# Optimization experiments

Hardware: AMD Instinct MI355X
Metric: run time of the kernel (lower is better)

## Reference

```python
import jax
import jax.numpy as jnp
from jax import lax

D_MODEL = 1024
BATCH = 2
SEQ = 8192
DEPTH = 2

GRID_W = 64
CTX_LEN = 256
HEAD_DIM = 64
A_HEADS = 8
A_KV_HEADS = 2
A_WINDOW = 128
A_BLOCK = 128
B_HEADS = 8
NA_ROWS = 8
NA_COLS = 16
QA_W = A_HEADS * HEAD_DIM
KVA_W = A_KV_HEADS * HEAD_DIM
QKVB_W = B_HEADS * HEAD_DIM
EVEN_SPLITS = (QA_W, QA_W + KVA_W, QA_W + 2 * KVA_W, QA_W + 2 * KVA_W + QKVB_W, QA_W + 2 * KVA_W + 2 * QKVB_W)
EVEN_IN = QA_W + 2 * KVA_W + 3 * QKVB_W
EVEN_OUT = (A_HEADS + B_HEADS) * HEAD_DIM
C_HEADS = 16
C_Q_RANK = 384
C_KV_RANK = 256
C_NOPE = 64
C_ROPE = 32
C_V = 64
C_IN = C_Q_RANK + C_KV_RANK + C_ROPE
C_OUT = C_HEADS * C_V
Q_BLOCK = 128
D_FF = 4 * D_MODEL
N_EVEN = (DEPTH + 1) // 2
N_ODD = DEPTH // 2
ROPE_THETA = 10000.0
NORM_EPS = 1e-6
NEG_INF = -1e30


def rms_norm(x, g):
    xf = x.astype(jnp.float32)
    y = xf * lax.rsqrt(jnp.mean(xf * xf, axis=-1, keepdims=True) + NORM_EPS)
    return (y * g.astype(jnp.float32)).astype(x.dtype)


def modulate(h, shift, scale):
    return h * (1 + scale) + shift


def adaln(cond, w, b):
    m = jax.nn.silu(cond) @ w + b
    return jnp.split(m[:, None, :], 6, axis=-1)


def rope_1d(x, pos):
    half = x.shape[-1] // 2
    inv = ROPE_THETA ** (-jnp.arange(half, dtype=jnp.float32) / half)
    ang = pos.astype(jnp.float32)[:, None] * inv[None, :]
    cos, sin = jnp.cos(ang)[:, None, :], jnp.sin(ang)[:, None, :]
    x1, x2 = x[..., :half], x[..., half:]
    return jnp.concatenate([x1 * cos - x2 * sin, x1 * sin + x2 * cos], axis=-1).astype(x.dtype)


def rope_2d(x, row, col):
    half = x.shape[-1] // 2
    return jnp.concatenate([rope_1d(x[..., :half], row), rope_1d(x[..., half:], col)], axis=-1)


def squared_relu_mlp(h, w1, w2):
    return jnp.square(jax.nn.relu(h @ w1)) @ w2


def ctx_self_attention(q, k, v, scale, sink=None):
    bsz, n, hq, dq = q.shape
    g = k.shape[2]
    r = hq // g
    qg = q.reshape(bsz, n, g, r, dq)
    s = jnp.einsum('bqgrd,bkgd->bgrqk', qg, k, preferred_element_type=jnp.float32) * scale
    if sink is not None:
        sk = jnp.broadcast_to(sink.astype(jnp.float32).reshape(g, r)[None, :, :, None, None], (bsz, g, r, n, 1))
        s = jnp.concatenate([s, sk], axis=-1)
    p = jax.nn.softmax(s, axis=-1)[..., :n].astype(v.dtype)
    o = jnp.einsum('bgrqk,bkgd->bqgrd', p, v)
    return o.reshape(bsz, n, hq * v.shape[-1])


def window_attention(q, k, v, kc, vc, sink):
    bsz, seq, hq, d = q.shape
    g = k.shape[2]
    r = hq // g
    nb = seq // A_BLOCK
    qb = q.reshape(bsz, nb, A_BLOCK, g, r, d)

    def band(t):
        tb = jnp.pad(t.reshape(bsz, nb, A_BLOCK, g, d), ((0, 0), (1, 1), (0, 0), (0, 0), (0, 0)))
        return jnp.concatenate([tb[:, :-2], tb[:, 1:-1], tb[:, 2:]], axis=2)

    kb, vb = band(k), band(v)
    qpos = jnp.arange(seq).reshape(nb, A_BLOCK)
    kpos = (jnp.arange(nb)[:, None] - 1) * A_BLOCK + jnp.arange(3 * A_BLOCK)[None, :]
    valid = ((kpos[:, None, :] >= 0) & (kpos[:, None, :] < seq)
             & (jnp.abs(qpos[:, :, None] - kpos[:, None, :]) <= A_WINDOW))
    scale = d ** -0.5
    s_loc = jnp.einsum('bnqgrd,bnkgd->bngrqk', qb, kb, preferred_element_type=jnp.float32) * scale
    s_loc = jnp.where(valid[None, :, None, None], s_loc, NEG_INF)
    s_ctx = jnp.einsum('bnqgrd,bcgd->bngrqc', qb, kc, preferred_element_type=jnp.float32) * scale
    s_sink = jnp.broadcast_to(sink.astype(jnp.float32).reshape(g, r)[None, None, :, :, None, None],
                              (bsz, nb, g, r, A_BLOCK, 1))
    p = jax.nn.softmax(jnp.concatenate([s_loc, s_ctx, s_sink], axis=-1), axis=-1).astype(v.dtype)
    nloc = 3 * A_BLOCK
    nctx = kc.shape[1]
    o = (jnp.einsum('bngrqk,bnkgd->bnqgrd', p[..., :nloc], vb)
         + jnp.einsum('bngrqc,bcgd->bnqgrd', p[..., nloc:nloc + nctx], vc))
    return o.reshape(bsz, seq, hq * d)


def neighbourhood_attention(q, k, v, kc, vc, rpb, rows_n):
    bsz, _, h, d = q.shape
    kh = min(NA_ROWS, rows_n)
    r = jnp.arange(rows_n)
    row_idx = jnp.clip(r - kh // 2, 0, rows_n - kh)[:, None] + jnp.arange(kh)[None, :]
    cq = jnp.arange(GRID_W)
    c0 = jnp.clip(cq - NA_COLS // 2, 0, GRID_W - NA_COLS)
    col_ok = (cq[None, :] >= c0[:, None]) & (cq[None, :] < c0[:, None] + NA_COLS)
    dri = row_idx - r[:, None] + NA_ROWS - 1
    dci = jnp.clip(cq[None, :] - cq[:, None], 1 - NA_COLS, NA_COLS - 1) + NA_COLS - 1
    bias = rpb.astype(jnp.float32)[:, dri[:, None, :, None], dci[None, :, None, :]]
    bias = jnp.moveaxis(bias, 0, 1)
    qg = q.reshape(bsz, rows_n, GRID_W, h, d)
    kg = k.reshape(bsz, rows_n, GRID_W, h, d)[:, row_idx]
    vg = v.reshape(bsz, rows_n, GRID_W, h, d)[:, row_idx]
    scale = d ** -0.5
    s_loc = jnp.einsum('brqhd,brikhd->brhqik', qg, kg, preferred_element_type=jnp.float32) * scale + bias[None]
    s_loc = jnp.where(col_ok[:, None, :], s_loc, NEG_INF).reshape(bsz, rows_n, h, GRID_W, kh * GRID_W)
    s_ctx = jnp.einsum('brqhd,bchd->brhqc', qg, kc, preferred_element_type=jnp.float32) * scale
    p = jax.nn.softmax(jnp.concatenate([s_loc, s_ctx], axis=-1), axis=-1).astype(v.dtype)
    nloc = kh * GRID_W
    p_loc = p[..., :nloc].reshape(bsz, rows_n, h, GRID_W, kh, GRID_W)
    o = jnp.einsum('brhqik,brikhd->brqhd', p_loc, vg) + jnp.einsum('brhqc,bchd->brqhd', p[..., nloc:], vc)
    return o.reshape(bsz, rows_n * GRID_W, h * d)


def blockwise_dense_attention(q, k, v, kc, vc, scale):
    bsz, seq, h, dq = q.shape
    nb = seq // Q_BLOCK
    kall = jnp.concatenate([kc, k], axis=1)
    vall = jnp.concatenate([vc, v], axis=1)
    qb = jnp.moveaxis(q.reshape(bsz, nb, Q_BLOCK, h, dq), 1, 0)

    def one_block(qblk):
        s = jnp.einsum('bqhd,bkhd->bhqk', qblk, kall, preferred_element_type=jnp.float32) * scale
        p = jax.nn.softmax(s, axis=-1).astype(vall.dtype)
        return jnp.einsum('bhqk,bkhd->bqhd', p, vall)

    o = lax.map(one_block, qb)
    return jnp.moveaxis(o, 0, 1).reshape(bsz, seq, h * v.shape[-1])


def even_mixer(h_lat, h_ctx, row, col, rows_n, w_in, w_out, a_qn, a_kn, a_sink, b_qn, b_kn, b_rpb, need_ctx_out):
    def heads(hh):
        bsz, n, _ = hh.shape
        qa, ka, va, qb, kb, vb = jnp.split(hh @ w_in, EVEN_SPLITS, axis=-1)
        qa = rms_norm(qa.reshape(bsz, n, A_HEADS, HEAD_DIM), a_qn)
        ka = rms_norm(ka.reshape(bsz, n, A_KV_HEADS, HEAD_DIM), a_kn)
        va = va.reshape(bsz, n, A_KV_HEADS, HEAD_DIM)
        qb = rms_norm(qb.reshape(bsz, n, B_HEADS, HEAD_DIM), b_qn)
        kb = rms_norm(kb.reshape(bsz, n, B_HEADS, HEAD_DIM), b_kn)
        vb = vb.reshape(bsz, n, B_HEADS, HEAD_DIM)
        return qa, ka, va, qb, kb, vb

    qa, ka, va, qb, kb, vb = heads(h_lat)
    qa_c, ka_c, va_c, qb_c, kb_c, vb_c = heads(h_ctx)
    qa = rope_2d(qa, row, col)
    ka = rope_2d(ka, row, col)
    o_a = window_attention(qa, ka, va, ka_c, va_c, a_sink)
    o_b = neighbourhood_attention(qb, kb, vb, kb_c, vb_c, b_rpb, rows_n)
    y_lat = jnp.concatenate([o_a, o_b], axis=-1) @ w_out
    y_ctx = None
    if need_ctx_out:
        scale = HEAD_DIM ** -0.5
        oa_c = ctx_self_attention(qa_c, ka_c, va_c, scale, a_sink)
        ob_c = ctx_self_attention(qb_c, kb_c, vb_c, scale)
        y_ctx = jnp.concatenate([oa_c, ob_c], axis=-1) @ w_out
    return y_lat, y_ctx


def mla_project(hh, w_in, qa_norm, kva_norm, w_uq, w_ukv, qn_nope, qn_rope, kn_nope, kn_rope):
    bsz, n, _ = hh.shape
    cq, ckv, kr = jnp.split(hh @ w_in, (C_Q_RANK, C_Q_RANK + C_KV_RANK), axis=-1)
    q = (rms_norm(cq, qa_norm) @ w_uq).reshape(bsz, n, C_HEADS, C_NOPE + C_ROPE)
    kv = (rms_norm(ckv, kva_norm) @ w_ukv).reshape(bsz, n, C_HEADS, C_NOPE + C_V)
    q_nope = rms_norm(q[..., :C_NOPE], qn_nope)
    q_rope = rms_norm(q[..., C_NOPE:], qn_rope)
    k_nope = rms_norm(kv[..., :C_NOPE], kn_nope)
    v = kv[..., C_NOPE:]
    k_rope = rms_norm(kr[:, :, None, :], kn_rope)
    return q_nope, q_rope, k_nope, k_rope, v


def odd_mixer(h_lat, h_ctx, row, col, w_in, qa_norm, kva_norm, w_uq, w_ukv,
              qn_nope, qn_rope, kn_nope, kn_rope, w_out, need_ctx_out):
    q_nope, q_rope, k_nope, k_rope, v = mla_project(h_lat, w_in, qa_norm, kva_norm, w_uq, w_ukv,
                                                    qn_nope, qn_rope, kn_nope, kn_rope)
    q = jnp.concatenate([q_nope, rope_2d(q_rope, row, col)], axis=-1)
    k_rope = rope_2d(k_rope, row, col)
    k = jnp.concatenate([k_nope, jnp.broadcast_to(k_rope, k_nope.shape[:-1] + (C_ROPE,))], axis=-1)
    qc_nope, qc_rope, kc_nope, kc_rope, vc = mla_project(h_ctx, w_in, qa_norm, kva_norm, w_uq, w_ukv,
                                                         qn_nope, qn_rope, kn_nope, kn_rope)
    kc = jnp.concatenate([kc_nope, jnp.broadcast_to(kc_rope, kc_nope.shape[:-1] + (C_ROPE,))], axis=-1)
    scale = (C_NOPE + C_ROPE) ** -0.5
    y_lat = blockwise_dense_attention(q, k, v, kc, vc, scale) @ w_out
    y_ctx = None
    if need_ctx_out:
        qc = jnp.concatenate([qc_nope, qc_rope], axis=-1)
        y_ctx = ctx_self_attention(qc, kc, vc, scale) @ w_out
    return y_lat, y_ctx


def setup_inputs(seed: int = 0) -> dict:
    key = jax.random.key(seed)
    ks = jax.random.split(key, 32)
    f32 = jnp.float32

    def nrm(k, shape, fan_in):
        return jax.random.normal(k, shape, f32) * fan_in ** -0.5

    def gain(k, shape):
        return 1.0 + 0.05 * jax.random.normal(k, shape, f32)

    return {
        'x': jax.random.normal(ks[0], (BATCH, SEQ, D_MODEL), f32),
        'c': jax.random.normal(ks[1], (BATCH, D_MODEL), f32),
        'ctx': jax.random.normal(ks[2], (BATCH, CTX_LEN, D_MODEL), f32),
        'c_ctx': jax.random.normal(ks[3], (D_MODEL,), f32),
        'ada_w': nrm(ks[4], (DEPTH, D_MODEL, 6 * D_MODEL), D_MODEL),
        'ada_b': 0.02 * jax.random.normal(ks[5], (DEPTH, 6 * D_MODEL), f32),
        'norm_mix': gain(ks[6], (DEPTH, D_MODEL)),
        'norm_mlp': gain(ks[7], (DEPTH, D_MODEL)),
        'mlp_w1': nrm(ks[8], (DEPTH, D_MODEL, D_FF), D_MODEL),
        'mlp_w2': nrm(ks[9], (DEPTH, D_FF, D_MODEL), D_FF),
        'e_w_in': nrm(ks[10], (N_EVEN, D_MODEL, EVEN_IN), D_MODEL),
# ... rest of the reference not shown
```

## Files before the change

### kernel.hip

```cpp
#include <hip/hip_runtime.h>
#include <cstdio>
#include <cstdint>
namespace pg8 {
#define PG8_LAS __attribute__((address_space(3)))
typedef unsigned short bf16_t;
typedef short bf16x8 __attribute__((ext_vector_type(8)));
typedef float f32x4 __attribute__((ext_vector_type(4)));
typedef unsigned u32x4 __attribute__((ext_vector_type(4)));
typedef unsigned u32x2 __attribute__((ext_vector_type(2)));
typedef unsigned u32x6 __attribute__((ext_vector_type(6)));
typedef unsigned u32x16 __attribute__((ext_vector_type(16)));
typedef __bf16 bf16x32 __attribute__((ext_vector_type(32)));
constexpr int BM = 256, BK = 64, HALF = 128, HTB = HALF * BK * 2  , STAGE_BYTES = 8 * HTB, NXCD = 8, WGM = 8;

__host__ __device__ __forceinline__ int lds_byte(int r, int c) { const int st = (r >> 4) * 2 + (c >> 5), rr = r & 15, cc = c & 31, ob = rr * 64 + cc * 2; return st * 1024 + (ob ^ (((ob >> 9) & 1) << 5)); }
__host__ __device__ __forceinline__ void stage_rc(int b, int& R, int& C) { const int st = b / 1024, sb = b % 1024, swz = sb ^ (((sb >> 9) & 1) << 5); R = (st >> 1) * 16 + swz / 64; C = (st & 1) * 32 + (swz % 64) / 2; }
__host__ __device__ __forceinline__ int perm32(int rho) { const int n = rho >> 4, i = rho & 15; return 8 * (i >> 2) + 4 * n + (i & 3); }

struct Unit { int pm, pn, kinfo; };
struct Gemm { const bf16_t* A; const bf16_t* Bt; int M, N, K; int mx = 0; };

struct StaticOrder {
    int nM, nN, nwg, G, c, ntK;
    int xtiles, xsh;
// ... 1074 lines not shown
        __builtin_amdgcn_s_sleep(1);
        if ((++sp & 255u) == 0u) { if (xb_ld(&bar[XB_TMO])) break; if (sp > XB_SPIN_CAP) { atomicAdd(&bar[XB_TMO], 1u); break; } }
    }
    nloc = mine > 0u ? mine : 1u; nx = cnt > 0u ? cnt : 1u;
}

__device__ __forceinline__ void xcd_barrier(const XcdBarrier& b) {
    asm volatile("s_waitcnt vmcnt(0)" ::: "memory");
    __syncthreads();
    if (threadIdx.x == 0) {
        unsigned* bar = b.bar;
        __builtin_amdgcn_s_waitcnt(0);
        unsigned nloc = b.st[0], nx = b.st[1];
        if (nloc == 0u) { xcd_barrier_complete(bar, b.x, nloc, nx); b.st[0] = nloc; b.st[1] = nx; }
        const unsigned old = xb_add(&bar[XB_XSUB(b.x)], 1u);
        const unsigned gen = old / nloc;
        if (old + 1u == (gen + 1u) * nloc) {
            __builtin_amdgcn_fence(__ATOMIC_RELEASE, "agent");
            asm volatile("s_waitcnt vmcnt(0)" ::: "memory");
            const unsigned og = xb_add(&bar[XB_TOP], 1u);
            const unsigned tg = og / nx;
            if (og + 1u == (tg + 1u) * nx) xb_add(&bar[XB_TOPGEN], 1u);
            else XB_SPIN(xb_ld(&bar[XB_TOPGEN]) == tg, bar);
            __builtin_amdgcn_fence(__ATOMIC_ACQUIRE, "agent");
            xb_add(&bar[XB_XGEN(b.x)], 1u);
            asm volatile("s_waitcnt vmcnt(0)" ::: "memory");
        } else {
            XB_SPIN(xb_ld(&bar[XB_XGEN(b.x)]) == gen, bar);
            __builtin_amdgcn_fence(__ATOMIC_ACQUIRE, "agent");
            asm volatile("s_waitcnt vmcnt(0)" ::: "memory");
        }
    }
    __syncthreads();
}


template <int K> __device__ __forceinline__ const float* ldarg() {
    auto ka = __builtin_amdgcn_kernarg_segment_ptr();
    const __attribute__((address_space(1))) float* p; asm volatile("s_load_dwordx2 %0, %1, %2\n\ts_waitcnt lgkmcnt(0)" : "=s"(p) : "s"(ka), "i"(K * 8) : "memory"); return (const float*)p;
}
#define ARG(k) (ldarg<k>())
#define ARG_OUT ((float*)ldarg<28>())
#define ARG_WS ((unsigned char*)ldarg<29>())
struct Frame {
    LAS unsigned char* lds;
    volatile LAS unsigned* MISC;
    gu32* ctl;
    int tid, lane, wave;
    int vcu, G, bx;
    float* out; unsigned char* ws;
};
__device__ __forceinline__ float shx(float v, int mask, int lane) { return __builtin_bit_cast(float, __builtin_amdgcn_ds_bpermute((lane ^ mask) << 2, __builtin_bit_cast(int, v))); }
__device__ __forceinline__ float wave_sum(float v, int lane) {
#pragma unroll
    for (int o = 1; o < 64; o <<= 1) v += shx(v, o, lane);
    return v;
}
__device__ __forceinline__ unsigned pk4f8(float a, float b, float c, float d) { int w = 0; w = __builtin_amdgcn_cvt_pk_fp8_f32(a, b, w, false); w = __builtin_amdgcn_cvt_pk_fp8_f32(c, d, w, true); return (unsigned)w; }
__device__ __forceinline__ void p0_transpose_item(const float* W, int K, int N, bf16* WT, int pmode, LAS float* scr, int item, int lane, bool f8 = false) {
    const int nblk = N / 32, kb = item / nblk, nb = item % nblk, k0 = 64 * kb, n0 = 32 * nb;
    int r0 = n0;
    if (pmode == 1) { const int h = n0 / 96, d = n0 % 96; r0 = d < 64 ? h * 64 + d : 1024 + h * 32 + (d - 64); }
    else if (pmode == 2) { const int h = n0 / 128, d = n0 % 128; r0 = d < 64 ? h * 64 + d : 1024 + h * 64 + (d - 64); }
#pragma unroll 8
    for (int i = 0; i < 32; ++i) { const int kk = 2 * i + (lane >> 5); scr[kk * 33 + (lane & 31)] = W[(size_t)(k0 + kk) * N + n0 + (lane & 31)]; }
    LDS_WAIT(); asm volatile("" ::: "memory");
    const int c = lane & 7;
#pragma unroll
    for (int j = 0; j < 4; ++j) { const int n = (lane >> 3) + 8 * j; const LAS float* s = scr + (8 * c) * 33 + n;
        if (f8) {
            v2u o; o.x = pk4f8(s[0 * 33] * 32.f, s[1 * 33] * 32.f, s[2 * 33] * 32.f, s[3 * 33] * 32.f); o.y = pk4f8(s[4 * 33] * 32.f, s[5 * 33] * 32.f, s[6 * 33] * 32.f, s[7 * 33] * 32.f);
            *(GAS v2u*)((unsigned char*)WT + (size_t)(r0 + n) * K + k0 + 8 * c) = o; continue; }
        v4u o; o.x = pk2(s[0 * 33], s[1 * 33]); o.y = pk2(s[2 * 33], s[3 * 33]); o.z = pk2(s[4 * 33], s[5 * 33]); o.w = pk2(s[6 * 33], s[7 * 33]);
        *(GAS v4u*)(WT + (size_t)(r0 + n) * K + k0 + 8 * c) = o; }
    LDS_WAIT(); asm volatile("" ::: "memory");
}
__device__ __forceinline__ float silu_f(float v) { return v / (1.f + __expf(-v)); }

__device__ __forceinline__ void p0_prologue(Frame& F) {
    LAS float* scr = (LAS float*)(F.lds + RING_OFF + F.wave * 16384);
    const float* c = ARG(1); const float* cctx = ARG(3);
    if (F.wave >= 5) {
        for (int it = F.vcu * 3 + (F.wave - 5); it < 2 * 24 * ADA_KS; it += F.G * 3) {
            const int l = it / (24 * ADA_KS), rem = it % (24 * ADA_KS), cg = rem / ADA_KS, ks = rem % ADA_KS;
            const float* W = ARG(4) + (size_t)l * DM * 6144 + cg * 256 + 4 * F.lane;
            f32x4 a0 = {0.f, 0.f, 0.f, 0.f}, a1 = a0, a2 = a0;
            const int kbeg = ks * (DM / ADA_KS);
#pragma unroll 8
            for (int k = kbeg; k < kbeg + DM / ADA_KS; ++k) {
                const f32x4 w = *(const GAS f32x4*)(W + (size_t)k * 6144);
                const float s0 = silu_f(c[k]), s1 = silu_f(c[DM + k]), s2 = silu_f(cctx[k]);
                a0 += w * s0; a1 += w * s1; a2 += w * s2;
            }
            float* P = (float*)(F.ws + WS_MODP) + ((size_t)(ks * 2 + l) * 3) * 6144 + cg * 256 + 4 * F.lane;
            *(GAS f32x4*)(P) = a0; *(GAS f32x4*)(P + 6144) = a1; *(GAS f32x4*)(P + 2 * 6144) = a2;
        }
    } else {
        const int gw = F.vcu * 5 + F.wave, NGW = F.G * 5;
        constexpr int I_QKV = 16 * 72, I_O = 16 * 32, I_1 = 16 * 128, I_2 = 64 * 32, I_IN = 16 * 21, I_UQ = 6 * 48, I_UKV = 4 * 64;
        constexpr int NITEMS = I_QKV + I_O + 2 * I_1 + 2 * I_2 + I_IN + I_UQ + I_UKV + I_O;
        for (int it = gw; it < NITEMS; it += NGW) {
            int r = it;
            if (r < I_QKV) { p0_transpose_item(ARG(10), DM, NQKV, (bf16*)(F.ws + WS_WQKV), 0, scr, r, F.lane, true); continue; } r -= I_QKV;
            if (r < I_O) { p0_transpose_item(ARG(11), DM, DM, (bf16*)(F.ws + WS_WO0), 0, scr, r, F.lane); continue; } r -= I_O;
            if (r < I_1) { p0_transpose_item(ARG(8), DM, FF, (bf16*)(F.ws + WS_W1_0), 0, scr, r, F.lane); continue; } r -= I_1;
            if (r < I_1) { p0_transpose_item(ARG(8) + (size_t)DM * FF, DM, FF, (bf16*)(F.ws + WS_W1_1), 0, scr, r, F.lane); continue; } r -= I_1;
            if (r < I_2) { p0_transpose_item(ARG(9), FF, DM, (bf16*)(F.ws + WS_W2_0), 0, scr, r, F.lane); continue; } r -= I_2;
            if (r < I_2) { p0_transpose_item(ARG(9) + (size_t)DM * FF, FF, DM, (bf16*)(F.ws + WS_W2_1), 0, scr, r, F.lane); continue; } r -= I_2;
            if (r < I_IN) { p0_transpose_item(ARG(18), DM, 672, (bf16*)(F.ws + WS_WIN), 0, scr, r, F.lane); continue; } r -= I_IN;
            if (r < I_UQ) { p0_transpose_item(ARG(21), 384, NUQ, (bf16*)(F.ws + WS_WUQ), 1, scr, r, F.lane); continue; } r -= I_UQ;
            if (r < I_UKV) { p0_transpose_item(ARG(22), 256, NUKV, (bf16*)(F.ws + WS_WUKV), 2, scr, r, F.lane); continue; } r -= I_UKV;
            p0_transpose_item(ARG(27), DM, DM, (bf16*)(F.ws + WS_WO1), 0, scr, r, F.lane);
        }
    }
    if (F.bx == 1 % F.G) {
        float* rt = (float*)(F.ws + WS_ROPE);
        for (int e = F.tid; e < 128 * 16; e += NWAVES * 64) { const int pos = e >> 4, i = e & 15; const float inv = exp2f(-(float)i * (13.287712379549449f / 16.f));
            float x = (float)pos * inv * 0.15915494309189535f; x -= rintf(x); const float c_ = __builtin_amdgcn_cosf(x), s_ = __builtin_amdgcn_sinf(x); rt[e] = c_; rt[2048 + e] = s_; ((unsigned*)(F.ws + WS_ROPEP))[e] = pk2(c_, s_); }
        for (int e = F.tid; e < 128 * 8; e += NWAVES * 64) { const int pos = e >> 3, i = e & 7; const float inv = exp2f(-(float)i * (13.287712379549449f / 8.f));
            float x = (float)pos * inv * 0.15915494309189535f; x -= rintf(x); const float c_ = __builtin_amdgcn_cosf(x), s_ = __builtin_amdgcn_sinf(x); rt[4096 + e] = c_; rt[5120 + e] = s_; ((unsigned*)(F.ws + WS_ROPEP))[2048 + e] = pk2(c_, s_); }
    }
    if (F.bx == 3 % F.G && F.tid < 64) {
        float* hp = (float*)(F.ws + WS_HPAR); const int i = F.tid;
        hp[i] = ARG(12)[i]; hp[64 + i] = ARG(13)[i]; hp[128 + i] = ARG(15)[i]; hp[192 + i] = ARG(16)[i]; hp[256 + i] = ARG(23)[i]; hp[320 + i] = ARG(24)[i & 31]; hp[384 + i] = ARG(25)[i];
        float a = fabsf(ARG(23)[i]), b_ = fabsf(ARG(25)[i]), c_ = fabsf(ARG(24)[i & 31]), d_ = fabsf(ARG(26)[i & 31]);
#pragma unroll
        for (int o_ = 1; o_ < 64; o_ <<= 1) { a = fmaxf(a, shx(a, o_, i)); b_ = fmaxf(b_, shx(b_, o_, i)); c_ = fmaxf(c_, shx(c_, o_, i)); d_ = fmaxf(d_, shx(d_, o_, i)); }
        const float bound = (64.f * a * b_ + 32.f * c_ * d_) * (0.10206207261596575f * 1.4426950408889634f);
        if (i == 0) hp[448] = (bound < 64.f && fmaxf(fmaxf(a, b_), fmaxf(c_, d_)) < 3.f) ? 1.f : 0.f;
        { float a2 = fabsf(ARG(12)[i]), b2 = fabsf(ARG(13)[i]), c2 = fabsf(ARG(15)[i]), d2 = fabsf(ARG(16)[i]), e2 = 0.f, f2 = fabsf(ARG(14)[i & 7]);
          for (int j = i; j < 8 * 465; j += 64) e2 = fmaxf(e2, fabsf(ARG(17)[j]));
#pragma unroll
          for (int o_ = 1; o_ < 64; o_ <<= 1) { a2 = fmaxf(a2, shx(a2, o_, i)); b2 = fmaxf(b2, shx(b2, o_, i)); c2 = fmaxf(c2, shx(c2, o_, i)); d2 = fmaxf(d2, shx(d2, o_, i)); e2 = fmaxf(e2, shx(e2, o_, i)); f2 = fmaxf(f2, shx(f2, o_, i)); }
          const float bound0 = fmaxf(fmaxf(8.f * a2 * b2, 8.f * c2 * d2 + e2), f2) * 1.4426950408889634f;
          if (i == 0) hp[449] = (bound0 < 64.f && fmaxf(fmaxf(a2, b2), fmaxf(c2, d2)) < 3.f) ? 1.f : 0.f; }
    }
    if (F.bx == 2 % F.G) {
        GAS v4u* z = (GAS v4u*)((bf16*)(F.ws + WS_WIN) + (size_t)672 * DM);
        unsigned zz = 0u; asm volatile("" : "+v"(zz));
        for (int e = F.tid; e < 96 * DM / 8; e += NWAVES * 64) z[e] = (v4u){zz, zz, zz, zz};
    }
}

__device__ __forceinline__ void norm_phase(Frame& F, const float* src_lat, const float* src_ctx, int nrows, const float* gw_, int layer, int which  , bool from_partials, const float* parts = nullptr, int nparts = 0, bool lat_bf16 = false, bool xn_fp8 = false) {
    LAS float* gl = (LAS float*)(F.lds + RING_OFF); LAS float* scl = gl + 1024; LAS float* shl = scl + 3 * 1024;
    const float* modp = (const float*)(F.ws + WS_MODP); const float* mod = (const float*)(F.ws + WS_MOD); const float* ada_b = ARG(5);
    const int offsh = which * 3072, offsc = which * 3072 + 1024;
    for (int i = F.tid; i < 1024; i += NWAVES * 64) {
        gl[i] = gw_[i];
#pragma unroll
        for (int cnd = 0; cnd < 3; ++cnd) {
            float sh, sc;
            if (from_partials) { sh = ada_b[layer * 6144 + offsh + i]; sc = ada_b[layer * 6144 + offsc + i];
                float ph[ADA_KS], pc[ADA_KS];
#pragma unroll
                for (int ks = 0; ks < ADA_KS; ++ks) { const float* p = modp + ((size_t)(ks * 2 + layer) * 3 + cnd) * 6144; ph[ks] = p[offsh + i]; pc[ks] = p[offsc + i]; }
#pragma unroll
                for (int ks = 0; ks < ADA_KS; ++ks) { sh += ph[ks]; sc += pc[ks]; } }
            else { sh = mod[(layer * 3 + cnd) * 6144 + offsh + i]; sc = mod[(layer * 3 + cnd) * 6144 + offsc + i]; }
            scl[cnd * 1024 + i] = 1.f + sc; shl[cnd * 1024 + i] = sh;
        }
    }
    if (from_partials) {
        float* modw = (float*)(F.ws + WS_MOD);
        for (int e = F.vcu * (NWAVES * 64) + F.tid; e < 2 * 3 * 6144; e += F.G * NWAVES * 64) {
            const int l = e / (3 * 6144), rem = e % (3 * 6144), cnd = rem / 6144, col = rem % 6144;
            float v = ada_b[l * 6144 + col];
            float pv[ADA_KS];
#pragma unroll
            for (int ks = 0; ks < ADA_KS; ++ks) pv[ks] = modp[((size_t)(ks * 2 + l) * 3 + cnd) * 6144 + col];
#pragma unroll
            for (int ks = 0; ks < ADA_KS; ++ks) v += pv[ks];
            modw[e] = v;
        }
    }
    __syncthreads();
    bf16* XN = (bf16*)(F.ws + WS_XN);
    const int gw = F.vcu * NWAVES + F.wave, NGW = F.G * NWAVES;
    for (int m = gw; m < nrows; m += NGW) {
        const float* xrow = m < ML ? src_lat + (size_t)m * DM : src_ctx + (size_t)(m - ML) * DM;
        const int cnd = m < SEQ ? 0 : (m < ML ? 1 : 2);
        const GAS f32x4* xr = (const GAS f32x4*)xrow + F.lane;
        f32x4 v[4]; float s = 0.f;
        if (lat_bf16 && m < ML) {
// ... 41 lines not shown

__device__ __forceinline__ void unpack8(const v4u w, float (&x)[8]) { x[0] = bflo(w.x); x[1] = bfhi(w.x); x[2] = bflo(w.y); x[3] = bfhi(w.y); x[4] = bflo(w.z); x[5] = bfhi(w.z); x[6] = bflo(w.w); x[7] = bfhi(w.w); }
__device__ __forceinline__ v4u pack8(const float (&x)[8]) { v4u w; w.x = pk2(x[0], x[1]); w.y = pk2(x[2], x[3]); w.z = pk2(x[4], x[5]); w.w = pk2(x[6], x[7]); return w; }

__device__ __forceinline__ void qknorm_phase(Frame& F) {
    bf16* QKV = (bf16*)(F.ws + WS_QKV);
    const float* rt = (const float*)(F.ws + WS_ROPE);
    const float* nw[4] = {ARG(12), ARG(13), ARG(15), ARG(16)};
    const float qscale = 0.125f * att::LOG2E;
    const int gw = F.vcu * NWAVES + F.wave, NGW = F.G * NWAVES;
    const int lane = F.lane, grp = lane >> 3, l8 = lane & 7;
    for (int m = gw; m < MR; m += NGW) {
        const bool lat = m < ML; const int t = m & (SEQ - 1); const int prow = t >> 6, pcol = t & 63;
        GAS v4u* rowp = (GAS v4u*)(QKV + (size_t)m * NQKV);
#pragma unroll
        for (int pass = 0; pass < 4; ++pass) {
            int type;
            if (pass == 0) type = 1; else if (pass == 1) type = grp < 2 ? 2 : (grp < 4 ? 0 : 3); else if (pass == 2) type = grp < 4 ? 3 : 4; else type = grp < 4 ? 4 : 0;
            const v4u w = rowp[pass * 64 + lane];
            float x[8]; unpack8(w, x);
            float ss = 0.f;
#pragma unroll
            for (int j = 0; j < 8; ++j) ss += x[j] * x[j];
            ss += shx(ss, 1, F.lane); ss += shx(ss, 2, F.lane); ss += shx(ss, 4, F.lane);
            const float rstd = 1.f / sqrtf(ss * (1.f / 64.f) + NORM_EPS);
            const float* g = type == 1 ? nw[0] : (type == 2 ? nw[1] : (type == 3 ? nw[2] : nw[3]));
            const f32x4 g0 = *(const GAS f32x4*)(g + l8 * 8), g1 = *(const GAS f32x4*)(g + l8 * 8 + 4);
            x[0] *= rstd * g0.x; x[1] *= rstd * g0.y; x[2] *= rstd * g0.z; x[3] *= rstd * g0.w; x[4] *= rstd * g1.x; x[5] *= rstd * g1.y; x[6] *= rstd * g1.z; x[7] *= rstd * g1.w;
            float px[8];
#pragma unroll
            for (int j = 0; j < 8; ++j) px[j] = shx(x[j], 2, F.lane);
            if (lat && (type == 1 || type == 2)) {
                const int pos = (l8 & 4) ? pcol : prow; const float* cs = rt + pos * 16 + (l8 & 1) * 8;
                const f32x4 c0 = *(const GAS f32x4*)(cs), c1 = *(const GAS f32x4*)(cs + 4), s0 = *(const GAS f32x4*)(cs + 2048), s1 = *(const GAS f32x4*)(cs + 2052);
                const float cc[8] = {c0.x, c0.y, c0.z, c0.w, c1.x, c1.y, c1.z, c1.w}, sn[8] = {s0.x, s0.y, s0.z, s0.w, s1.x, s1.y, s1.z, s1.w};
                const float sgn = (l8 & 2) ? 1.f : -1.f;
#pragma unroll
                for (int j = 0; j < 8; ++j) x[j] = x[j] * cc[j] + sgn * px[j] * sn[j];
            }
            if (type == 1 || type == 3) {
#pragma unroll
                for (int j = 0; j < 8; ++j) x[j] *= qscale;
            }
            if (type != 0) rowp[pass * 64 + lane] = pack8(x);
        }
    }
}

__device__ __forceinline__ void cnorm_phase(Frame& F) {
    const bf16* CQKV = (const bf16*)(F.ws + WS_CQKV); bf16* CQN = (bf16*)(F.ws + WS_CQN); bf16* CKVN = (bf16*)(F.ws + WS_CKVN); bf16* KR = (bf16*)(F.ws + WS_KR);
    const float* rt = (const float*)(F.ws + WS_ROPE) + 4096;
    const float* gq = ARG(19); const float* gkv = ARG(20); const float* gkr = ARG(26);
    const int gw = F.vcu * NWAVES + F.wave, NGW = F.G * NWAVES; const int lane = F.lane;
    for (int m = gw; m < MR; m += NGW) {
        const bool lat = m < ML; const int t = m & (SEQ - 1); const int prow = t >> 6, pcol = t & 63;
        const GAS v4u* rowp = (const GAS v4u*)(CQKV + (size_t)m * NCIN);
        const v4u w0 = rowp[lane]; v4u w1 = {0u, 0u, 0u, 0u}; if (lane < 32) w1 = rowp[64 + lane];
        float x0[8], x1[8]; unpack8(w0, x0); unpack8(w1, x1);
        float s0 = 0.f, s1 = 0.f;
#pragma unroll
        for (int j = 0; j < 8; ++j) { s0 += x0[j] * x0[j]; s1 += x1[j] * x1[j]; }
        const float ssq = wave_sum(lane < 48 ? s0 : 0.f, F.lane);
        const float sskv = wave_sum((lane >= 48 ? s0 : 0.f) + (lane < 16 ? s1 : 0.f), F.lane);
        const float sskr = wave_sum((lane >= 16 && lane < 20) ? s1 : 0.f, F.lane);
        const float rq = 1.f / sqrtf(ssq * (1.f / 384.f) + NORM_EPS), rkv = 1.f / sqrtf(sskv * (1.f / 256.f) + NORM_EPS), rkr = 1.f / sqrtf(sskr * (1.f / 32.f) + NORM_EPS);
        { const float* g = lane < 48 ? gq + lane * 8 : gkv + (lane - 48) * 8; const float r = lane < 48 ? rq : rkv;
          const f32x4 g0 = *(const GAS f32x4*)(g), g1 = *(const GAS f32x4*)(g + 4);
          float y[8] = {x0[0] * r * g0.x, x0[1] * r * g0.y, x0[2] * r * g0.z, x0[3] * r * g0.w, x0[4] * r * g1.x, x0[5] * r * g1.y, x0[6] * r * g1.z, x0[7] * r * g1.w};
          if (lane < 48) *(GAS v4u*)(CQN + (size_t)m * 384 + lane * 8) = pack8(y); else *(GAS v4u*)(CKVN + (size_t)m * 256 + (lane - 48) * 8) = pack8(y); }
        { const int li = lane < 16 ? lane : (lane < 20 ? lane - 16 : 0);
          const float* g = lane < 16 ? gkv + 128 + li * 8 : gkr + li * 8; const float r = lane < 16 ? rkv : rkr;
          const f32x4 g0 = *(const GAS f32x4*)(g), g1 = *(const GAS f32x4*)(g + 4);
          float y[8] = {x1[0] * r * g0.x, x1[1] * r * g0.y, x1[2] * r * g0.z, x1[3] * r * g0.w, x1[4] * r * g1.x, x1[5] * r * g1.y, x1[6] * r * g1.z, x1[7] * r * g1.w};
          float py[8];
#pragma unroll
          for (int j = 0; j < 8; ++j) py[j] = shx(y[j], 1, F.lane);
          if (lat && lane >= 16 && lane < 20) {
              const int pos = (lane & 2) ? pcol : prow; const float* cs = rt + pos * 8;
              const f32x4 c0 = *(const GAS f32x4*)(cs), c1 = *(const GAS f32x4*)(cs + 4), sa = *(const GAS f32x4*)(cs + 1024), sb = *(const GAS f32x4*)(cs + 1028);
              const float cc[8] = {c0.x, c0.y, c0.z, c0.w, c1.x, c1.y, c1.z, c1.w}, sn[8] = {sa.x, sa.y, sa.z, sa.w, sb.x, sb.y, sb.z, sb.w};
              const float sgn = (lane & 1) ? 1.f : -1.f;
#pragma unroll
              for (int j = 0; j < 8; ++j) y[j] = y[j] * cc[j] + sgn * py[j] * sn[j];
          }
          if (lane < 16) *(GAS v4u*)(CKVN + (size_t)m * 256 + 128 + lane * 8) = pack8(y);
          else if (lane < 20) *(GAS v4u*)(KR + (size_t)m * 32 + (lane - 16) * 8) = pack8(y); }
    }
}

__device__ __forceinline__ void hnorm_phase(Frame& F) {
    bf16* Q = (bf16*)(F.ws + WS_Q1); bf16* KV = (bf16*)(F.ws + WS_KV1);
    const float* rt = (const float*)(F.ws + WS_ROPE) + 4096;
    const float* gqn = ARG(23); const float* gqr = ARG(24); const float* gkn = ARG(25);
    const float qscale = 0.10206207261596575f * att::LOG2E;
    const int gw = F.vcu * NWAVES + F.wave, NGW = F.G * NWAVES; const int lane = F.lane, l8 = lane & 7, l4 = lane & 3;
    for (int m = gw; m < MR; m += NGW) {
        const bool lat = m < ML; const int t = m & (SEQ - 1); const int prow = t >> 6, pcol = t & 63;
        { GAS v4u* rowp = (GAS v4u*)(KV + (size_t)m * NUKV);
          const f32x4 g0 = *(const GAS f32x4*)(gkn + l8 * 8), g1 = *(const GAS f32x4*)(gkn + l8 * 8 + 4);
#pragma unroll
          for (int pass = 0; pass < 2; ++pass) {
              float x[8]; unpack8(rowp[pass * 64 + lane], x); float ss = 0.f;
#pragma unroll
              for (int j = 0; j < 8; ++j) ss += x[j] * x[j];
              ss += shx(ss, 1, F.lane); ss += shx(ss, 2, F.lane); ss += shx(ss, 4, F.lane);
              const float r = 1.f / sqrtf(ss * (1.f / 64.f) + NORM_EPS);
              x[0] *= r * g0.x; x[1] *= r * g0.y; x[2] *= r * g0.z; x[3] *= r * g0.w; x[4] *= r * g1.x; x[5] *= r * g1.y; x[6] *= r * g1.z; x[7] *= r * g1.w;
              rowp[pass * 64 + lane] = pack8(x); } }
        if (lat) {
            GAS v4u* rowp = (GAS v4u*)(Q + (size_t)m * NUQ);
            { const f32x4 g0 = *(const GAS f32x4*)(gqn + l8 * 8), g1 = *(const GAS f32x4*)(gqn + l8 * 8 + 4);
#pragma unroll
              for (int pass = 0; pass < 2; ++pass) {
                  float x[8]; unpack8(rowp[pass * 64 + lane], x); float ss = 0.f;
#pragma unroll
                  for (int j = 0; j < 8; ++j) ss += x[j] * x[j];
                  ss += shx(ss, 1, F.lane); ss += shx(ss, 2, F.lane); ss += shx(ss, 4, F.lane);
                  const float r = qscale / sqrtf(ss * (1.f / 64.f) + NORM_EPS);
                  x[0] *= r * g0.x; x[1] *= r * g0.y; x[2] *= r * g0.z; x[3] *= r * g0.w; x[4] *= r * g1.x; x[5] *= r * g1.y; x[6] *= r * g1.z; x[7] *= r * g1.w;
                  rowp[pass * 64 + lane] = pack8(x); } }
            {
              const f32x4 g0 = *(const GAS f32x4*)(gqr + l4 * 8), g1 = *(const GAS f32x4*)(gqr + l4 * 8 + 4);
              float x[8]; unpack8(rowp[128 + lane], x); float ss = 0.f;
#pragma unroll
              for (int j = 0; j < 8; ++j) ss += x[j] * x[j];
              ss += shx(ss, 1, F.lane); ss += shx(ss, 2, F.lane);
              const float r = 1.f / sqrtf(ss * (1.f / 32.f) + NORM_EPS);
              x[0] *= r * g0.x; x[1] *= r * g0.y; x[2] *= r * g0.z; x[3] *= r * g0.w; x[4] *= r * g1.x; x[5] *= r * g1.y; x[6] *= r * g1.z; x[7] *= r * g1.w;
              float px[8];
#pragma unroll
              for (int j = 0; j < 8; ++j) px[j] = shx(x[j], 1, F.lane);
              const int pos = (l4 & 2) ? pcol : prow; const float* cs = rt + pos * 8;
              const f32x4 c0 = *(const GAS f32x4*)(cs), c1 = *(const GAS f32x4*)(cs + 4), sa = *(const GAS f32x4*)(cs + 1024), sb = *(const GAS f32x4*)(cs + 1028);
              const float cc[8] = {c0.x, c0.y, c0.z, c0.w, c1.x, c1.y, c1.z, c1.w}, sn[8] = {sa.x, sa.y, sa.z, sa.w, sb.x, sb.y, sb.z, sb.w};
              const float sgn = (l4 & 1) ? 1.f : -1.f;
#pragma unroll
              for (int j = 0; j < 8; ++j) x[j] = (x[j] * cc[j] + sgn * px[j] * sn[j]) * qscale;
              rowp[128 + lane] = pack8(x); }
        }
// ... 63 lines not shown
    }
}

#ifndef PHASE_MASK
#define PHASE_MASK 0xFFFFFu
#endif
#ifndef PHASE_REP
#define PHASE_REP 0u
#endif
struct Args { const float* in[28]; float* out; unsigned char* ws; int ph_lo, ph_hi; };
constexpr int N_PHASES = 19;
__global__ void __launch_bounds__(NWAVES * 64, 2) fwd_kernel(Args args) {
    extern __shared__ __attribute__((aligned(16))) unsigned char lds[];
    for (int u = threadIdx.x; u < (LDS_BYTES - LDSCTL_OFF) / 4; u += NWAVES * 64) ((LAS unsigned*)((LAS unsigned char*)lds + LDSCTL_OFF))[u] = 0u;
    __syncthreads();
    if (!MK_PER_PHASE) (void)xcd_barrier_post((unsigned*)((gu32*)(ARG_WS + WS_CTL) + CW_BAR), (volatile LAS unsigned*)((LAS unsigned char*)lds + MISC_OFF) + 8);
    const int wv0_ = __builtin_amdgcn_readfirstlane((int)threadIdx.x >> 6);
    for (int ph2 = 2 * args.ph_lo; ph2 < 2 * args.ph_hi; ++ph2) {
        const int ph = ph2 >> 1; if ((ph2 & 1) && !((PHASE_REP >> ph) & 1)) continue;
        if (ph == 3 || ph == 14) continue;
        Frame F;
        { int t_ = wv0_ * 64 + (int)__builtin_amdgcn_mbcnt_hi(~0u, __builtin_amdgcn_mbcnt_lo(~0u, 0u)); asm volatile("" : "+v"(t_)); int b_ = blockIdx.x; asm volatile("" : "+s"(b_)); int g_ = gridDim.x; asm volatile("" : "+s"(g_)); F.tid = t_; F.bx = b_; F.G = g_; }
        F.lds = (LAS unsigned char*)lds; F.MISC = (volatile LAS unsigned*)(F.lds + MISC_OFF);
        F.lane = F.tid & 63; F.wave = __builtin_amdgcn_readfirstlane(F.tid >> 6);
        F.vcu = (F.G % 8 == 0) ? (F.bx % 8) * (F.G / 8) + F.bx / 8 : F.bx;
        F.ws = ARG_WS; F.out = ARG_OUT; F.ctl = (gu32*)(F.ws + WS_CTL);
        XcdBarrier bar; bar.bar = (unsigned*)(F.ctl + CW_BAR); bar.x = xb_xcc_id(); bar.st = F.MISC + 8;
        float* ctxres = (float*)(F.ws + WS_CTXRES);
        const float* mod = (const float*)(F.ws + WS_MOD);
        int gk = 0, xrows = 0, xS = 0;
        pg8::Gemm g{nullptr, nullptr, 0, 0, 0, 0}; pg8::EpiAny ea{0, nullptr, nullptr, nullptr, nullptr, 0, 0};
        switch (ph) {
        case 0: if (!((PHASE_MASK >> 0) & 1)) break; p0_prologue(F); break;
        case 1: if (!((PHASE_MASK >> 1) & 1)) break; norm_phase(F, ARG(0), ARG(2), MR, ARG(6), 0, 0, true, nullptr, 0, false, true); break;
        case 2: if (!((PHASE_MASK >> 2) & 1)) break; gk = 1; g = pg8::Gemm{(const bf16*)(F.ws + WS_XN), (const bf16*)(F.ws + WS_WQKV), MR, NQKV, DM / 2, 1}; ea = pg8::EpiAny{3, (const float*)(F.ws + WS_HPAR), (void*)(F.ws + WS_QKV), (float*)(F.ws + WS_K6E), (const float*)(F.ws + WS_ROPEP), NQKV, 0}; break;
        case 4: if (!((PHASE_MASK >> 4) & 1)) break; attn0_phase(F); break;
        case 5: if (!((PHASE_MASK >> 5) & 1)) break; gk = 2; g = pg8::Gemm{(const bf16*)(F.ws + WS_O0), (const bf16*)(F.ws + WS_WO0), ML, DM, DM}; xrows = MC; xS = 2; ea = pg8::EpiAny{2, ARG(0), (void*)F.out, (float*)(F.ws + WS_PART5), mod + 2048, 0, 2}; break;
        case 6: if (!((PHASE_MASK >> 6) & 1)) break; norm_phase(F, F.out, ctxres, MR, ARG(7), 0, 1, false, (const float*)(F.ws + WS_PART5), 4, true); break;
        case 7: if (!((PHASE_MASK >> 7) & 1)) break; gk = 1; g = pg8::Gemm{(const bf16*)(F.ws + WS_XN), (const bf16*)(F.ws + WS_W1_0), MR, FF, DM}; ea = pg8::EpiAny{1, nullptr, (void*)(F.ws + WS_H), nullptr, nullptr, FF, 1}; break;
        case 8: if (!((PHASE_MASK >> 8) & 1)) break; gk = 2; g = pg8::Gemm{(const bf16*)(F.ws + WS_H), (const bf16*)(F.ws + WS_W2_0), ML, DM, FF}; xrows = MC; xS = 4; ea = pg8::EpiAny{2, F.out, (void*)F.out, (float*)(F.ws + WS_PART8), mod + 5120, 0, 3}; break;
        case 9: if (!((PHASE_MASK >> 9) & 1)) break; norm_phase(F, F.out, ctxres, MR, ARG(6) + DM, 1, 0, false, (const float*)(F.ws + WS_PART8), 16, true); break;
        case 10: if (!((PHASE_MASK >> 10) & 1)) break; gk = 1; g = pg8::Gemm{(const bf16*)(F.ws + WS_XN), (const bf16*)(F.ws + WS_WIN), MR, NCIN, DM}; ea = pg8::EpiAny{1, nullptr, (void*)(F.ws + WS_CQKV), nullptr, nullptr, NCIN, 0}; break;
        case 11: if (!((PHASE_MASK >> 11) & 1)) break; cnorm_phase(F); break;
        case 12: if (!((PHASE_MASK >> 12) & 1)) break; kr6_pass(F); gk = 1; g = pg8::Gemm{(const bf16*)(F.ws + WS_CQN), (const bf16*)(F.ws + WS_WUQ), ML, NUQ, 384}; ea = pg8::EpiAny{3, (const float*)(F.ws + WS_HPAR), (void*)(F.ws + WS_Q1), nullptr, (const float*)(F.ws + WS_ROPEP), NUQ, 1}; break;
        case 13: if (!((PHASE_MASK >> 13) & 1)) break; gk = 1; g = pg8::Gemm{(const bf16*)(F.ws + WS_CKVN), (const bf16*)(F.ws + WS_WUKV), MR, NUKV, 256}; ea = pg8::EpiAny{3, (const float*)(F.ws + WS_HPAR), (void*)(F.ws + WS_KV1), (float*)(F.ws + WS_K6N), (const float*)(F.ws + WS_ROPEP), NUKV, 2}; break;
        case 15: if (!((PHASE_MASK >> 15) & 1)) break; attn1_phase(F); break;
        case 16: if (!((PHASE_MASK >> 16) & 1)) break; gk = 2; g = pg8::Gemm{(const bf16*)(F.ws + WS_O1), (const bf16*)(F.ws + WS_WO1), ML, DM, DM}; ea = pg8::EpiAny{2, F.out, (void*)(F.ws + WS_XR), ctxres, mod + 3 * 6144 + 2048, 0, 3}; break;
        case 17: if (!((PHASE_MASK >> 17) & 1)) break; norm_phase(F, (const float*)(F.ws + WS_XR), ctxres, ML, ARG(7) + DM, 1, 1, false, nullptr, 0, true); break;
        case 18: if (!((PHASE_MASK >> 18) & 1)) break; gk = 1; g = pg8::Gemm{(const bf16*)(F.ws + WS_XN), (const bf16*)(F.ws + WS_W1_1), ML, FF, DM}; ea = pg8::EpiAny{1, nullptr, (void*)(F.ws + WS_H), nullptr, nullptr, FF, 1}; break;
        case 19: if (!((PHASE_MASK >> 19) & 1)) break; gk = 2; g = pg8::Gemm{(const bf16*)(F.ws + WS_H), (const bf16*)(F.ws + WS_W2_1), ML, DM, FF}; ea = pg8::EpiAny{2, (const float*)(F.ws + WS_XR), (void*)F.out, ctxres, mod + 3 * 6144 + 5120, 0, 1}; break;
        default: break;
        }
        ea.scr = F.lds + LDSCTL_OFF + 4096;
        if (gk != 0) { pg8::StaticOrder S; S.init(g.M, g.N, g.K, F.G, F.bx, xrows, xS);
            if (g.mx) pg8::gemm_phase<pg8::EpiAny, pg8::StaticOrder, true, true, true>(F.lds + RING_OFF, g, S, ea, F.tid);
            else pg8::gemm_phase<pg8::EpiAny, pg8::StaticOrder, true, true, false>(F.lds + RING_OFF, g, S, ea, F.tid); }
        const bool last_ = (ph == args.ph_hi - 1) && ((ph2 & 1) || !((PHASE_REP >> ph) & 1));
        if (!MK_PER_PHASE && !last_ && ph != 12) xcd_barrier(bar);
        else __syncthreads();
    }
}

extern "C" void kernel_launch(void* const* d_in, const int* in_sizes, int n_in, void* d_out, int out_size, void* d_ws, size_t ws_size, hipStream_t stream) {
    static int grid = 0;
    if (grid == 0) {
        if (n_in != 28 || in_sizes[0] != ML * DM || out_size != ML * DM || ws_size < WS_END) { fprintf(stderr, "kernel_launch: unexpected shapes: n_in %d in0 %d out %d ws %zu\n", n_in, n_in > 0 ? in_sizes[0] : -1, out_size, ws_size); grid = -1; return; }
        int dev = 0, cus = 0, per_cu = 0;
        if (hipGetDevice(&dev) != hipSuccess || hipDeviceGetAttribute(&cus, hipDeviceAttributeMultiprocessorCount, dev) != hipSuccess) { fprintf(stderr, "kernel_launch: device query failed\n"); grid = -1; return; }
        if (hipFuncSetAttribute((const void*)fwd_kernel, hipFuncAttributeMaxDynamicSharedMemorySize, LDS_BYTES) != hipSuccess) { fprintf(stderr, "kernel_launch: hipFuncSetAttribute failed\n"); grid = -1; return; }
        if (hipOccupancyMaxActiveBlocksPerMultiprocessor(&per_cu, (const void*)fwd_kernel, NWAVES * 64, LDS_BYTES) != hipSuccess || per_cu < 1)
            fprintf(stderr, "kernel_launch: note: occupancy query reports %d workgroups per CU\n", per_cu);
        (void)hipGetLastError();
        grid = cus;
    }
    if (grid < 0) return;
    if (hipMemsetAsync((char*)d_ws + WS_CTL, 0, CTL_ZERO_BYTES, stream) != hipSuccess) { fprintf(stderr, "kernel_launch: hipMemsetAsync failed\n"); return; }
    Args a{};
    for (int i = 0; i < 28; ++i) a.in[i] = (const float*)d_in[i];
    a.out = (float*)d_out; a.ws = (unsigned char*)d_ws;
#if MK_PER_PHASE
    for (int ph = 0; ph <= N_PHASES; ++ph) { a.ph_lo = ph; a.ph_hi = ph + 1; hipLaunchKernelGGL(fwd_kernel, dim3(grid), dim3(NWAVES * 64), LDS_BYTES, stream, a); }
#else
    a.ph_lo = 0; a.ph_hi = N_PHASES + 1;
    hipLaunchKernelGGL(fwd_kernel, dim3(grid), dim3(NWAVES * 64), LDS_BYTES, stream, a);
#endif
    const hipError_t le = hipPeekAtLastError();
    if (le != hipSuccess) fprintf(stderr, "kernel_launch: launch failed: %s\n", hipGetErrorName(le));
}
```

Before: 1.576 ms.

## Use DPP wave reduction, prefetch rows in norm pass, rotate phase-13 tile order

Several unrelated micro-optimizations land together. wave_sum now uses DPP row rotations plus readlane instead of six ds_bpermute shuffles. The small parameter-bound setup runs on the last wave, and its rpb max loop is unrolled four ways. The kr6 norm pass hoists the gain loads out of the loop, prefetches the next row, and loads the rope tables ahead of time. The phase-13 GEMM offsets its block index by half the grid, likely to spread work differently after the preceding phase. These changes trim latency in small phases but add register pressure, and the ordering shift may or may not balance load.

```diff
diff --git a/kernel.hip b/kernel.hip
--- a/kernel.hip
+++ b/kernel.hip
@@ -1150,9 +1150,12 @@
 };
 __device__ __forceinline__ float shx(float v, int mask, int lane) { return __builtin_bit_cast(float, __builtin_amdgcn_ds_bpermute((lane ^ mask) << 2, __builtin_bit_cast(int, v))); }
 __device__ __forceinline__ float wave_sum(float v, int lane) {
-#pragma unroll
-    for (int o = 1; o < 64; o <<= 1) v += shx(v, o, lane);
-    return v;
+    (void)lane;
+#define WS_ROR(x, n) __builtin_bit_cast(float, __builtin_amdgcn_update_dpp(0, __builtin_bit_cast(int, x), 0x120 | (n), 0xf, 0xf, false))
+    v += WS_ROR(v, 8); v += WS_ROR(v, 4); v += WS_ROR(v, 2); v += WS_ROR(v, 1);
+#undef WS_ROR
+    const int b = __builtin_bit_cast(int, v);
+    return (__builtin_bit_cast(float, __builtin_amdgcn_readlane(b, 0)) + __builtin_bit_cast(float, __builtin_amdgcn_readlane(b, 16))) + (__builtin_bit_cast(float, __builtin_amdgcn_readlane(b, 32)) + __builtin_bit_cast(float, __builtin_amdgcn_readlane(b, 48)));
 }
 __device__ __forceinline__ unsigned pk4f8(float a, float b, float c, float d) { int w = 0; w = __builtin_amdgcn_cvt_pk_fp8_f32(a, b, w, false); w = __builtin_amdgcn_cvt_pk_fp8_f32(c, d, w, true); return (unsigned)w; }
 __device__ __forceinline__ void p0_transpose_item(const float* W, int K, int N, bf16* WT, int pmode, LAS float* scr, int item, int lane, bool f8 = false) {
@@ -1218,8 +1221,8 @@
         for (int e = F.tid; e < 128 * 8; e += NWAVES * 64) { const int pos = e >> 3, i = e & 7; const float inv = exp2f(-(float)i * (13.287712379549449f / 8.f));
             float x = (float)pos * inv * 0.15915494309189535f; x -= rintf(x); const float c_ = __builtin_amdgcn_cosf(x), s_ = __builtin_amdgcn_sinf(x); rt[4096 + e] = c_; rt[5120 + e] = s_; ((unsigned*)(F.ws + WS_ROPEP))[2048 + e] = pk2(c_, s_); }
     }
-    if (F.bx == 3 % F.G && F.tid < 64) {
-        float* hp = (float*)(F.ws + WS_HPAR); const int i = F.tid;
+    if (F.bx == 3 % F.G && F.wave == NWAVES - 1) {
+        float* hp = (float*)(F.ws + WS_HPAR); const int i = F.lane;
         hp[i] = ARG(12)[i]; hp[64 + i] = ARG(13)[i]; hp[128 + i] = ARG(15)[i]; hp[192 + i] = ARG(16)[i]; hp[256 + i] = ARG(23)[i]; hp[320 + i] = ARG(24)[i & 31]; hp[384 + i] = ARG(25)[i];
         float a = fabsf(ARG(23)[i]), b_ = fabsf(ARG(25)[i]), c_ = fabsf(ARG(24)[i & 31]), d_ = fabsf(ARG(26)[i & 31]);
 #pragma unroll
@@ -1227,7 +1230,10 @@
         const float bound = (64.f * a * b_ + 32.f * c_ * d_) * (0.10206207261596575f * 1.4426950408889634f);
         if (i == 0) hp[448] = (bound < 64.f && fmaxf(fmaxf(a, b_), fmaxf(c_, d_)) < 3.f) ? 1.f : 0.f;
         { float a2 = fabsf(ARG(12)[i]), b2 = fabsf(ARG(13)[i]), c2 = fabsf(ARG(15)[i]), d2 = fabsf(ARG(16)[i]), e2 = 0.f, f2 = fabsf(ARG(14)[i & 7]);
-          for (int j = i; j < 8 * 465; j += 64) e2 = fmaxf(e2, fabsf(ARG(17)[j]));
+          const float* rpbp = ARG(17);
+          float e3 = 0.f, e4 = 0.f, e5 = 0.f;
+          for (int j = i; j < 8 * 465; j += 256) { e2 = fmaxf(e2, fabsf(rpbp[j])); if (j + 64 < 8 * 465) e3 = fmaxf(e3, fabsf(rpbp[j + 64])); if (j + 128 < 8 * 465) e4 = fmaxf(e4, fabsf(rpbp[j + 128])); if (j + 192 < 8 * 465) e5 = fmaxf(e5, fabsf(rpbp[j + 192])); }
+          e2 = fmaxf(fmaxf(e2, e3), fmaxf(e4, e5));
 #pragma unroll
           for (int o_ = 1; o_ < 64; o_ <<= 1) { a2 = fmaxf(a2, shx(a2, o_, i)); b2 = fmaxf(b2, shx(b2, o_, i)); c2 = fmaxf(c2, shx(c2, o_, i)); d2 = fmaxf(d2, shx(d2, o_, i)); e2 = fmaxf(e2, shx(e2, o_, i)); f2 = fmaxf(f2, shx(f2, o_, i)); }
           const float bound0 = fmaxf(fmaxf(8.f * a2 * b2, 8.f * c2 * d2 + e2), f2) * 1.4426950408889634f;
@@ -1375,10 +1381,18 @@
     const float* rt = (const float*)(F.ws + WS_ROPE) + 4096;
     const float* gq = ARG(19); const float* gkv = ARG(20); const float* gkr = ARG(26);
     const int gw = F.vcu * NWAVES + F.wave, NGW = F.G * NWAVES; const int lane = F.lane;
+    const float* gA = lane < 48 ? gq + lane * 8 : gkv + (lane - 48) * 8;
+    const int li = lane < 16 ? lane : (lane < 20 ? lane - 16 : 0);
+    const float* gB = lane < 16 ? gkv + 128 + li * 8 : gkr + li * 8;
+    const f32x4 gA0 = *(const GAS f32x4*)(gA), gA1 = *(const GAS f32x4*)(gA + 4), gB0 = *(const GAS f32x4*)(gB), gB1 = *(const GAS f32x4*)(gB + 4);
+    v4u w0 = {0u, 0u, 0u, 0u}, w1 = {0u, 0u, 0u, 0u};
+    if (gw < MR) { const GAS v4u* rowp = (const GAS v4u*)(CQKV + (size_t)gw * NCIN); w0 = rowp[lane]; if (lane < 32) w1 = rowp[64 + lane]; }
     for (int m = gw; m < MR; m += NGW) {
         const bool lat = m < ML; const int t = m & (SEQ - 1); const int prow = t >> 6, pcol = t & 63;
-        const GAS v4u* rowp = (const GAS v4u*)(CQKV + (size_t)m * NCIN);
-        const v4u w0 = rowp[lane]; v4u w1 = {0u, 0u, 0u, 0u}; if (lane < 32) w1 = rowp[64 + lane];
+        const int pos = (lane & 2) ? pcol : prow; const float* cs = rt + pos * 8;
+        const f32x4 c0 = *(const GAS f32x4*)(cs), c1 = *(const GAS f32x4*)(cs + 4), sa = *(const GAS f32x4*)(cs + 1024), sb = *(const GAS f32x4*)(cs + 1028);
+        v4u n0 = {0u, 0u, 0u, 0u}, n1 = {0u, 0u, 0u, 0u};
+        if (m + NGW < MR) { const GAS v4u* rowp = (const GAS v4u*)(CQKV + (size_t)(m + NGW) * NCIN); n0 = rowp[lane]; if (lane < 32) n1 = rowp[64 + lane]; }
         float x0[8], x1[8]; unpack8(w0, x0); unpack8(w1, x1);
         float s0 = 0.f, s1 = 0.f;
 #pragma unroll
@@ -1387,20 +1401,15 @@
         const float sskv = wave_sum((lane >= 48 ? s0 : 0.f) + (lane < 16 ? s1 : 0.f), F.lane);
         const float sskr = wave_sum((lane >= 16 && lane < 20) ? s1 : 0.f, F.lane);
         const float rq = 1.f / sqrtf(ssq * (1.f / 384.f) + NORM_EPS), rkv = 1.f / sqrtf(sskv * (1.f / 256.f) + NORM_EPS), rkr = 1.f / sqrtf(sskr * (1.f / 32.f) + NORM_EPS);
-        { const float* g = lane < 48 ? gq + lane * 8 : gkv + (lane - 48) * 8; const float r = lane < 48 ? rq : rkv;
-          const f32x4 g0 = *(const GAS f32x4*)(g), g1 = *(const GAS f32x4*)(g + 4);
-          float y[8] = {x0[0] * r * g0.x, x0[1] * r * g0.y, x0[2] * r * g0.z, x0[3] * r * g0.w, x0[4] * r * g1.x, x0[5] * r * g1.y, x0[6] * r * g1.z, x0[7] * r * g1.w};
+        { const float r = lane < 48 ? rq : rkv;
+          float y[8] = {x0[0] * r * gA0.x, x0[1] * r * gA0.y, x0[2] * r * gA0.z, x0[3] * r * gA0.w, x0[4] * r * gA1.x, x0[5] * r * gA1.y, x0[6] * r * gA1.z, x0[7] * r * gA1.w};
           if (lane < 48) *(GAS v4u*)(CQN + (size_t)m * 384 + lane * 8) = pack8(y); else *(GAS v4u*)(CKVN + (size_t)m * 256 + (lane - 48) * 8) = pack8(y); }
-        { const int li = lane < 16 ? lane : (lane < 20 ? lane - 16 : 0);
-          const float* g = lane < 16 ? gkv + 128 + li * 8 : gkr + li * 8; const float r = lane < 16 ? rkv : rkr;
-          const f32x4 g0 = *(const GAS f32x4*)(g), g1 = *(const GAS f32x4*)(g + 4);
-          float y[8] = {x1[0] * r * g0.x, x1[1] * r * g0.y, x1[2] * r * g0.z, x1[3] * r * g0.w, x1[4] * r * g1.x, x1[5] * r * g1.y, x1[6] * r * g1.z, x1[7] * r * g1.w};
+        { const float r = lane < 16 ? rkv : rkr;
+          float y[8] = {x1[0] * r * gB0.x, x1[1] * r * gB0.y, x1[2] * r * gB0.z, x1[3] * r * gB0.w, x1[4] * r * gB1.x, x1[5] * r * gB1.y, x1[6] * r * gB1.z, x1[7] * r * gB1.w};
           float py[8];
 #pragma unroll
           for (int j = 0; j < 8; ++j) py[j] = shx(y[j], 1, F.lane);
           if (lat && lane >= 16 && lane < 20) {
-              const int pos = (lane & 2) ? pcol : prow; const float* cs = rt + pos * 8;
-              const f32x4 c0 = *(const GAS f32x4*)(cs), c1 = *(const GAS f32x4*)(cs + 4), sa = *(const GAS f32x4*)(cs + 1024), sb = *(const GAS f32x4*)(cs + 1028);
               const float cc[8] = {c0.x, c0.y, c0.z, c0.w, c1.x, c1.y, c1.z, c1.w}, sn[8] = {sa.x, sa.y, sa.z, sa.w, sb.x, sb.y, sb.z, sb.w};
               const float sgn = (lane & 1) ? 1.f : -1.f;
 #pragma unroll
@@ -1408,6 +1417,7 @@
           }
           if (lane < 16) *(GAS v4u*)(CKVN + (size_t)m * 256 + 128 + lane * 8) = pack8(y);
           else if (lane < 20) *(GAS v4u*)(KR + (size_t)m * 32 + (lane - 16) * 8) = pack8(y); }
+        w0 = n0; w1 = n1;
     }
 }
 
@@ -1577,7 +1587,7 @@
         default: break;
         }
         ea.scr = F.lds + LDSCTL_OFF + 4096;
-        if (gk != 0) { pg8::StaticOrder S; S.init(g.M, g.N, g.K, F.G, F.bx, xrows, xS);
+        if (gk != 0) { pg8::StaticOrder S; S.init(g.M, g.N, g.K, F.G, ph == 13 ? (F.bx + F.G / 2) % F.G : F.bx, xrows, xS);
             if (g.mx) pg8::gemm_phase<pg8::EpiAny, pg8::StaticOrder, true, true, true>(F.lds + RING_OFF, g, S, ea, F.tid);
             else pg8::gemm_phase<pg8::EpiAny, pg8::StaticOrder, true, true, false>(F.lds + RING_OFF, g, S, ea, F.tid); }
         const bool last_ = (ph == args.ph_hi - 1) && ((ph2 & 1) || !((PHASE_REP >> ph) & 1));
```

After: 1.551 ms. About the same (-1.6%).
